# Optimization experiments

Hardware: AMD Instinct MI355X
Metric: run time of the kernel (lower is better)

Reference implementation:

```python
"""Interleaved hybrid backbone for a diffusion / flow-matching generator over latent tokens.

Layer i uses token mixer (i mod 2): 0 = bidirectional Conformer convolution module,
1 = bidirectional multi-scale retention (RetNet, chunkwise-recurrent form). Every layer is
followed by a dense SwiGLU FFN. All sub-layers are pre-RMSNorm with adaLN modulation
(shift, scale, gate from SiLU(c) for latent tokens, SiLU(c_ctx) for context tokens) and plain
residual adds; one final RMSNorm on the latent stream.

The context sequence is an un-noised prefix of the same trunk (same weights). Context tokens
read only context tokens; latent tokens read all context tokens and all latent tokens:
  * convolution module: context and latent are two separate sequences (zero padding each);
  * retention: one context scan per direction, and each latent scan starts from its own
    direction's final context state.

Inputs:  x (BATCH, SEQ, D_MODEL), c (BATCH, D_MODEL), ctx (BATCH, CTX_LEN, D_MODEL),
         c_ctx (D_MODEL,), plus per-layer parameters stacked along a leading layer axis.
Output:  latent stream (BATCH, SEQ, D_MODEL).
"""
import jax, jax.numpy as jnp
from jax import lax

D_MODEL = 1024
BATCH = 1
SEQ = 16384
DEPTH = 4

CTX_LEN = 256
GRID_W = 64
N_MIXERS = 2
CONV_KERNEL = 31
CONV_PAD = CONV_KERNEL // 2
RET_HEADS = 4
RET_DK = D_MODEL // RET_HEADS
RET_DV = 2 * RET_DK
RET_QK_W = RET_HEADS * RET_DK
RET_V_W = RET_HEADS * RET_DV
RET_IN_W = 2 * RET_QK_W + 3 * RET_V_W
RET_CHUNK = 128
ROPE_BASE = 10000.0
D_FF = -(-8 * D_MODEL // (3 * 256)) * 256
NORM_EPS = 1e-6
LN_EPS = 1e-5


def rms_norm(x, g):
    xf = x.astype(jnp.float32)
    y = xf * lax.rsqrt(jnp.mean(jnp.square(xf), axis=-1, keepdims=True) + NORM_EPS)
    return y.astype(x.dtype) * g


def layer_norm(x, g, b):
    xf = x.astype(jnp.float32)
    mu = jnp.mean(xf, axis=-1, keepdims=True)
    var = jnp.mean(jnp.square(xf - mu), axis=-1, keepdims=True)
    return ((xf - mu) * lax.rsqrt(var + LN_EPS)).astype(x.dtype) * g + b


def swiglu(h, w_in, w_out):
    gt, up = jnp.split(h @ w_in, 2, axis=-1)
    return (jax.nn.silu(gt) * up) @ w_out


def conv_module(h, pw1_w, pw1_b, dw_w, dw_b, ln_g, ln_b, pw2_w, pw2_b):
    """Conformer convolution module on one sequence h (B, T, D)."""
    a, gt = jnp.split(h @ pw1_w + pw1_b, 2, axis=-1)
    u = a * jax.nn.sigmoid(gt)
    u = lax.conv_general_dilated(
        u, dw_w[:, None, :].astype(u.dtype), window_strides=(1,),
        padding=[(CONV_PAD, CONV_PAD)], dimension_numbers=("NWC", "WIO", "NWC"),
        feature_group_count=D_MODEL) + dw_b
    u = jax.nn.silu(layer_norm(u, ln_g, ln_b))
    return u @ pw2_w + pw2_b


def axial_rope(n_rows):
    """2D axial rotary tables (T, RET_DK): first half of dims rotates by row, second by column."""
    row = jnp.repeat(jnp.arange(n_rows, dtype=jnp.float32), GRID_W)
    col = jnp.tile(jnp.arange(GRID_W, dtype=jnp.float32), n_rows)
    quarter = RET_DK // 4
    inv = ROPE_BASE ** (-jnp.arange(quarter, dtype=jnp.float32) / quarter)
    ar = row[:, None] * inv
    ac = col[:, None] * inv
    ang = jnp.concatenate([ar, ar, ac, ac], axis=-1)
    return jnp.cos(ang), jnp.sin(ang)


def apply_rope(t, cos, sin):
    r1, r2, c1, c2 = jnp.split(t, 4, axis=-1)
    rot = jnp.concatenate([-r2, r1, -c2, c1], axis=-1)
    return t * cos[None, :, None, :].astype(t.dtype) + rot * sin[None, :, None, :].astype(t.dtype)


def retention_scan(q, k, v, gamma, state0):
    """Chunkwise-recurrent retention. q, k: (B, H, T, DK); v: (B, H, T, DV); gamma: (H,);
    state0: (B, H, DK, DV) float32. Returns outputs (B, H, T, DV) float32 and final state."""
    b, h, t, _ = q.shape
    n = t // RET_CHUNK

    def chunks(a):
        return jnp.moveaxis(a.astype(jnp.float32).reshape(b, h, n, RET_CHUNK, a.shape[-1]), 2, 0)

    log_g = jnp.log(gamma.astype(jnp.float32))
    idx = jnp.arange(RET_CHUNK, dtype=jnp.float32)
    rel = idx[:, None] - idx[None, :]
    decay_intra = jnp.where(rel >= 0, jnp.exp(jnp.maximum(rel, 0.0)[None] * log_g[:, None, None]), 0.0)
    q_decay = jnp.exp((idx + 1.0)[None, :] * log_g[:, None])
    k_decay = jnp.exp((RET_CHUNK - 1.0 - idx)[None, :] * log_g[:, None])
    chunk_decay = jnp.exp(RET_CHUNK * log_g)[:, None, None]

    def step(state, qkv):
        qc, kc, vc = qkv
        scores = jnp.einsum('bhid,bhjd->bhij', qc, kc) * decay_intra
        out = (jnp.einsum('bhij,bhjv->bhiv', scores, vc)
               + jnp.einsum('bhid,bhdv->bhiv', qc, state) * q_decay[None, :, :, None])
        state = state * chunk_decay + jnp.einsum('bhjd,bhjv->bhdv', kc * k_decay[None, :, :, None], vc)
        return state, out

    state, out = lax.scan(step, state0, (chunks(q), chunks(k), chunks(v)))
    out = jnp.moveaxis(out, 0, 2).reshape(b, h, t, -1)
    return out, state


def head_norm(y):
    y = y * lax.rsqrt(jnp.mean(jnp.square(y), axis=-1, keepdims=True) + NORM_EPS)
    b, h, t, dv = y.shape
    return y.transpose(0, 2, 1, 3).reshape(b, t, h * dv)


def retention_mixer(h_lat, h_ctx, w_in, log2_eps, w_out, cos, sin, need_ctx_out):
    """Bidirectional multi-scale retention with context prefix state carry-over."""
    gamma = 1.0 - jnp.exp2(log2_eps.astype(jnp.float32))

    def project(h, rope):
        b, t, _ = h.shape
        q, k, v, gf, gb = jnp.split(
            h @ w_in, [RET_QK_W, 2 * RET_QK_W, 2 * RET_QK_W + RET_V_W, 2 * RET_QK_W + 2 * RET_V_W], axis=-1)
        q = q.reshape(b, t, RET_HEADS, RET_DK)
        k = k.reshape(b, t, RET_HEADS, RET_DK)
        if rope:
            q = apply_rope(q, cos, sin)
            k = apply_rope(k, cos, sin)
        k = k * (RET_DK ** -0.5)
        v = v.reshape(b, t, RET_HEADS, RET_DV)
        heads = lambda a: a.transpose(0, 2, 1, 3)
        return heads(q), heads(k), heads(v), gf, gb

    flip = lambda a: jnp.flip(a, axis=2)
    q_c, k_c, v_c, gf_c, gb_c = project(h_ctx, False)
    q_l, k_l, v_l, gf_l, gb_l = project(h_lat, True)
    zero = jnp.zeros((h_lat.shape[0], RET_HEADS, RET_DK, RET_DV), jnp.float32)

    yf_c, s_f = retention_scan(q_c, k_c, v_c, gamma[0], zero)
    yb_c, s_b = retention_scan(flip(q_c), flip(k_c), flip(v_c), gamma[1], zero)
    yf_l, _ = retention_scan(q_l, k_l, v_l, gamma[0], s_f)
    yb_l, _ = retention_scan(flip(q_l), flip(k_l), flip(v_l), gamma[1], s_b)

    def merge(yf, yb, gf, gb):
        y = jax.nn.silu(gf) * head_norm(yf).astype(gf.dtype) + jax.nn.silu(gb) * head_norm(yb).astype(gb.dtype)
        return y @ w_out

    out_lat = merge(yf_l, flip(yb_l), gf_l, gb_l)
    out_ctx = merge(yf_c, flip(yb_c), gf_c, gb_c) if need_ctx_out else None
    return out_lat, out_ctx


def setup_inputs(seed: int = 0) -> dict:
    key = jax.random.key(seed)
    ks = jax.random.split(key, 24)
    n_conv = (DEPTH + N_MIXERS - 1) // N_MIXERS
    n_ret = DEPTH // N_MIXERS
    nrm = lambda k, shape, fan_in, s=1.0: jax.random.normal(k, shape, jnp.float32) * (s * fan_in ** -0.5)
    gain = lambda k, shape: 1.0 + 0.02 * jax.random.normal(k, shape, jnp.float32)
    bias = lambda k, shape: 0.02 * jax.random.normal(k, shape, jnp.float32)
    log2_eps = (-5.0 - jnp.arange(RET_HEADS, dtype=jnp.float32))[None, None, :] \
        + 0.1 * jax.random.normal(ks[17], (n_ret, 2, RET_HEADS), jnp.float32)
    return {
        "x": jax.random.normal(ks[0], (BATCH, SEQ, D_MODEL), jnp.float32),
        "c": jax.random.normal(ks[1], (BATCH, D_MODEL), jnp.float32),
        "ctx": jax.random.normal(ks[2], (BATCH, CTX_LEN, D_MODEL), jnp.float32),
        "c_ctx": jax.random.normal(ks[3], (D_MODEL,), jnp.float32),
        "mod_w": nrm(ks[4], (DEPTH, D_MODEL, 6 * D_MODEL), D_MODEL, 0.5),
        "mod_b": bias(ks[5], (DEPTH, 6 * D_MODEL)),
        "norm1_g": gain(ks[6], (DEPTH, D_MODEL)),
        "norm2_g": gain(ks[7], (DEPTH, D_MODEL)),
        "conv_pw1_w": nrm(ks[8], (n_conv, D_MODEL, 2 * D_MODEL), D_MODEL),
        "conv_pw1_b": bias(ks[9], (n_conv, 2 * D_MODEL)),
        "conv_dw_w": nrm(ks[10], (n_conv, CONV_KERNEL, D_MODEL), CONV_KERNEL),
        "conv_dw_b": bias(ks[11], (n_conv, D_MODEL)),
        "conv_ln_g": gain(ks[12], (n_conv, D_MODEL)),
        "conv_ln_b": bias(ks[13], (n_conv, D_MODEL)),
        "conv_pw2_w": nrm(ks[14], (n_conv, D_MODEL, D_MODEL), D_MODEL),
        "conv_pw2_b": bias(ks[15], (n_conv, D_MODEL)),
        "ret_w_in": nrm(ks[16], (n_ret, D_MODEL, RET_IN_W), D_MODEL),
        "ret_log2_eps": log2_eps,
        "ret_w_out": nrm(ks[18], (n_ret, RET_V_W, D_MODEL), RET_V_W),
        "ffn_w_in": nrm(ks[19], (DEPTH, D_MODEL, 2 * D_FF), D_MODEL),
        "ffn_w_out": nrm(ks[20], (DEPTH, D_FF, D_MODEL), D_FF),
        "final_norm_g": gain(ks[21], (D_MODEL,)),
    }


def reference(x, c, ctx, c_ctx, mod_w, mod_b, norm1_g, norm2_g,
              conv_pw1_w, conv_pw1_b, conv_dw_w, conv_dw_b, conv_ln_g, conv_ln_b, conv_pw2_w, conv_pw2_b,
              ret_w_in, ret_log2_eps, ret_w_out, ffn_w_in, ffn_w_out, final_norm_g):
    n_tok = x.shape[1]
    ROWS = n_tok // GRID_W
    cos, sin = axial_rope(ROWS)
    silu_c = jax.nn.silu(c)[:, None, :]
    silu_cc = jax.nn.silu(c_ctx)
    ctx_s = ctx

    for i in range(DEPTH):
        last = i == DEPTH - 1
        j = i // N_MIXERS
        m_lat = jnp.split(silu_c @ mod_w[i] + mod_b[i], 6, axis=-1)
        m_ctx = jnp.split(silu_cc @ mod_w[i] + mod_b[i], 6, axis=-1)
        h_lat = rms_norm(x, norm1_g[i]) * (1 + m_lat[1]) + m_lat[0]

        if i % N_MIXERS == 0:
            conv_args = (conv_pw1_w[j], conv_pw1_b[j], conv_dw_w[j], conv_dw_b[j],
                         conv_ln_g[j], conv_ln_b[j], conv_pw2_w[j], conv_pw2_b[j])
            y_lat = conv_module(h_lat, *conv_args)
            if not last:
                h_ctx = rms_norm(ctx_s, norm1_g[i]) * (1 + m_ctx[1]) + m_ctx[0]
                y_ctx = conv_module(h_ctx, *conv_args)
        else:
            h_ctx = rms_norm(ctx_s, norm1_g[i]) * (1 + m_ctx[1]) + m_ctx[0]
            y_lat, y_ctx = retention_mixer(h_lat, h_ctx, ret_w_in[j], ret_log2_eps[j], ret_w_out[j],
                                           cos, sin, not last)

        x = x + m_lat[2] * y_lat
        x = x + m_lat[5] * swiglu(rms_norm(x, norm2_g[i]) * (1 + m_lat[4]) + m_lat[3], ffn_w_in[i], ffn_w_out[i])
        if not last:
            ctx_s = ctx_s + m_ctx[2] * y_ctx
            ctx_s = ctx_s + m_ctx[5] * swiglu(rms_norm(ctx_s, norm2_g[i]) * (1 + m_ctx[4]) + m_ctx[3],
                                              ffn_w_in[i], ffn_w_out[i])

    return rms_norm(x, final_norm_g)
```

## Files before the change

### kernel.hip

```cpp
#include <hip/hip_runtime.h>
#include <cstdio>
#include <cstdint>
#include <utility>

#ifndef ONE_LAUNCH
#define ONE_LAUNCH 1
#endif

typedef unsigned short bf16_t;
typedef short bf16x8 __attribute__((ext_vector_type(8)));
typedef float f32x4 __attribute__((ext_vector_type(4)));
typedef float f32x2 __attribute__((ext_vector_type(2)));
typedef unsigned u32x2 __attribute__((ext_vector_type(2)));
typedef unsigned u32x4 __attribute__((ext_vector_type(4)));
typedef __bf16 bf16x2_t __attribute__((ext_vector_type(2)));
typedef short s16x4 __attribute__((ext_vector_type(4)));
#define LAS __attribute__((address_space(3)))

constexpr int D = 1024, T = 16384, TC = 256, R = T + TC, NH = 4, DK = 256, DV = 512, QKW = 1024, VW = 2048, INW = 8192, DFF = 2816, FF2 = 5632, CK = 31, DEPTH = 4;
constexpr int NSLOT = 33;
constexpr float NORM_EPS = 1e-6f, LN_EPS = 1e-5f;

constexpr size_t MiB = 1u << 20, KiB = 1u << 10;
constexpr size_t WS_CTL = 0, CTL_ZERO_BYTES = 1 * MiB;
// ... 23 lines not shown

__device__ __forceinline__ unsigned pk2(float lo, float hi) { f32x2 v = {lo, hi}; bf16x2_t b = __builtin_convertvector(v, bf16x2_t); return __builtin_bit_cast(unsigned, b); }
__device__ __forceinline__ float bflo(unsigned u) { return __uint_as_float(u << 16); }
__device__ __forceinline__ float bfhi(unsigned u) { return __uint_as_float(u & 0xffff0000u); }
__device__ __forceinline__ float sigmf(float x) { return __builtin_amdgcn_rcpf(1.f + __builtin_amdgcn_exp2f(-1.4426950408889634f * x)); }
__device__ __forceinline__ float siluf(float x) { return x * sigmf(x); }
__device__ __forceinline__ float wave_sum63(float v) {
    v += __builtin_bit_cast(float, __builtin_amdgcn_update_dpp(0, __builtin_bit_cast(int, v), 0xB1, 0xF, 0xF, false));
    v += __builtin_bit_cast(float, __builtin_amdgcn_update_dpp(0, __builtin_bit_cast(int, v), 0x4E, 0xF, 0xF, false));
    v += __builtin_bit_cast(float, __builtin_amdgcn_update_dpp(0, __builtin_bit_cast(int, v), 0x141, 0xF, 0xF, false));
    v += __builtin_bit_cast(float, __builtin_amdgcn_update_dpp(0, __builtin_bit_cast(int, v), 0x140, 0xF, 0xF, false));
    v += __builtin_bit_cast(float, __builtin_amdgcn_update_dpp(0, __builtin_bit_cast(int, v), 0x142, 0xA, 0xF, false));
    v += __builtin_bit_cast(float, __builtin_amdgcn_update_dpp(0, __builtin_bit_cast(int, v), 0x143, 0xC, 0xF, false));
    return v;
}
__device__ __forceinline__ int perm_glu(int n, int H) { if (n < H) return 32 * (n >> 4) + (n & 15); const int n2 = n - H; return 32 * (n2 >> 4) + 16 + (n2 & 15); }
__device__ __forceinline__ int perm_win(int n) {
    if (n >= 2 * QKW) return n;
    const int part = n >> 10, hn = n & 1023, h = hn >> 8, d = hn & 255, quarter = d >> 6, idx = d & 63;
    const int Gp = (quarter >> 1) * 4 + (idx >> 4), i = (quarter & 1) * 16 + (idx & 15);
    return part * 1024 + h * 256 + 32 * Gp + i;
}
__device__ __forceinline__ int perm_any(int mode, int n, int H) { return mode == 0 ? n : (mode == 1 ? perm_glu(n, H) : perm_win(n)); }

struct Args { const float* in[22]; float* out; unsigned char* ws; int ph_lo, ph_hi; };

struct Ctx {
    LAS unsigned char* lds;
    int tid, lane, wave, G, bid;
    const float* const* in; float* out; unsigned char* ws;
};

// ... 68 lines not shown
            *(u32x4*)(P.WT + (size_t)perm_any(P.pmode, P.n0 + n, P.H) * P.K + P.k0 + 8 * c) = o; }
        asm volatile("s_waitcnt lgkmcnt(0)" ::: "memory");
        P = Pn; have = havn;
#pragma unroll
        for (int q = 0; q < 8; ++q) v[q] = vn[q];
    }
}

__device__ __forceinline__ float row_rs(const float* stats, int row, int fq) {
    const f32x4 p = *(const f32x4*)(stats + (size_t)row * 16 + 4 * fq);
    float s = (p[0] + p[1]) + (p[2] + p[3]);
    s += __shfl_xor(s, 16); s += __shfl_xor(s, 32);
    return 1.0f / sqrtf(s * (1.0f / 1024.0f) + NORM_EPS);
}
struct EpiGLU {
    static constexpr bool STATS = false, NEEDRS = true;
    unsigned char* ws; int cvoff  , cvstride  , outoff  , ldo, act;
    float* stats;
    __device__ __forceinline__ float row_begin(int row, int fq) const { return row_rs((const float*)(ws + WS_STATS), row, fq); }
    __device__ __forceinline__ float item(int row, int colp, f32x4 v0, f32x4 v1, float rs) const {
        const float* cv = (const float*)ws + cvoff + (row < T ? 0 : cvstride);
        const f32x4 ca = *(const f32x4*)(cv + colp), cg = *(const f32x4*)(cv + colp + 16);
        float o[4];
#pragma unroll
        for (int e = 0; e < 4; ++e) { const float a = rs * v0[e] + ca[e], g = rs * v1[e] + cg[e]; o[e] = act == 0 ? a * sigmf(g) : siluf(a) * g; }
        const int oc = (colp >> 5) * 16 + (colp & 15);
        u32x2 w; w.x = pk2(o[0], o[1]); w.y = pk2(o[2], o[3]);
        *(u32x2*)((bf16_t*)(ws + outoff) + (size_t)row * ldo + oc) = w;
        return 0.f;
    }
};
struct EpiRes {
    static constexpr bool STATS = true, NEEDRS = false;
    unsigned char* ws; float* xl; const float* xin  ; const float* cin  ; const float* bias;
    int mgoff  , snoff  ;
    float* stats;
    __device__ __forceinline__ float row_begin(int, int) const { return 1.f; }
    __device__ __forceinline__ float item(int row, int colp, f32x4 v0, f32x4 v1, float) const {
        const bool lat = row < T;
        float* xr = lat ? xl + (size_t)row * 1024 : (float*)(ws + WS_XCTX) + (size_t)(row - T) * 1024;
        const float* xi = lat ? xin + (size_t)row * 1024 : cin + (size_t)(row - T) * 1024;
        const float* mg = (const float*)ws + mgoff + (lat ? 0 : 6144); const float* sn = (const float*)ws + snoff + (lat ? 0 : 1024);
        bf16_t* xs = (bf16_t*)(ws + WS_XS);
        float ss = 0.f;
#pragma unroll
        for (int hlf = 0; hlf < 2; ++hlf) {
            const int c = colp + 16 * hlf; const f32x4 v = hlf ? v1 : v0;
            const f32x4 xo = *(const f32x4*)(xi + c), m4 = *(const f32x4*)(mg + c);
            f32x4 b4 = {0.f, 0.f, 0.f, 0.f}; if (bias) b4 = *(const f32x4*)(bias + c);
            const f32x4 xn = xo + m4 * (v + b4);
            *(f32x4*)(xr + c) = xn;
            ss += (xn[0] * xn[0] + xn[1] * xn[1]) + (xn[2] * xn[2] + xn[3] * xn[3]);
            if (snoff >= 0) { const f32x4 s4 = *(const f32x4*)(sn + c); u32x2 w; w.x = pk2(xn[0] * s4[0], xn[1] * s4[1]); w.y = pk2(xn[2] * s4[2], xn[3] * s4[3]);
                *(u32x2*)(xs + (size_t)row * 1024 + c) = w; }
        }
        return ss;
    }
};
struct EpiWin {
    static constexpr bool STATS = false, NEEDRS = true;
    unsigned char* ws; int cvoff;
    float* stats;
    __device__ __forceinline__ float row_begin(int row, int fq) const { return row_rs((const float*)(ws + WS_STATS), row, fq); }
    __device__ __forceinline__ float item(int row, int colp, f32x4 v0, f32x4 v1, float rs) const {
        const float* cv = (const float*)ws + cvoff + (row < T ? 0 : 8192);
        const f32x4 c0 = *(const f32x4*)(cv + colp), c1 = *(const f32x4*)(cv + colp + 16);
        f32x4 a = v0 * rs + c0, b = v1 * rs + c1;
        if (colp < 2048) {
            if (row < T) {
                const int Gp = (colp >> 5) & 7, idx0 = 16 * (Gp & 3) + (colp & 15);
                const int ti = (Gp >> 2) ? 256 + (row & 63) : (row >> 6);
                const f32x4 cs = *(const f32x4*)((const float*)(ws + WS_TABC) + ti * 64 + idx0), sn = *(const f32x4*)((const float*)(ws + WS_TABS) + ti * 64 + idx0);
                const f32x4 o1 = a * cs - b * sn, o2 = b * cs + a * sn; a = o1; b = o2;
            }
            bf16_t* dst = (bf16_t*)(ws + WS_Q);
            if (colp >= 1024) { dst = (bf16_t*)(ws + WS_K); a = a * 0.0625f; b = b * 0.0625f; }
            const int c = colp & 1023;
            u32x2 w; w.x = pk2(a[0], a[1]); w.y = pk2(a[2], a[3]); *(u32x2*)(dst + (size_t)row * 1024 + c) = w;
            w.x = pk2(b[0], b[1]); w.y = pk2(b[2], b[3]); *(u32x2*)(dst + (size_t)row * 1024 + c + 16) = w;
        } else if (colp < 4096) {
            const int c = colp - 2048;
            bf16_t* vt = (bf16_t*)(ws + WS_VT);
#pragma unroll
            for (int e = 0; e < 4; ++e) { vt[(size_t)(c + e) * R + row] = (bf16_t)(pk2(a[e], 0.f) & 0xffffu); vt[(size_t)(c + 16 + e) * R + row] = (bf16_t)(pk2(b[e], 0.f) & 0xffffu); }
        } else {
            bf16_t* dst = (bf16_t*)(ws + (colp < 6144 ? WS_GF : WS_GB)); const int c = (colp - 4096) & 2047;
            u32x2 w; w.x = pk2(a[0], a[1]); w.y = pk2(a[2], a[3]); *(u32x2*)(dst + (size_t)row * 2048 + c) = w;
            w.x = pk2(b[0], b[1]); w.y = pk2(b[2], b[3]); *(u32x2*)(dst + (size_t)row * 2048 + c + 16) = w;
        }
        return 0.f;
    }
};

namespace pg8 {
#define PG8_LAS __attribute__((address_space(3)))
typedef unsigned short bf16_t;
typedef short bf16x8 __attribute__((ext_vector_type(8)));
typedef float f32x4 __attribute__((ext_vector_type(4)));
typedef unsigned u32x4 __attribute__((ext_vector_type(4)));
constexpr int BM = 256, BK = 64, HALF = 128, HTB = HALF * BK * 2  , STAGE_BYTES = 8 * HTB, NXCD = 8, WGM = 8;

__host__ __device__ __forceinline__ int lds_byte(int r, int c) { const int st = (r >> 4) * 2 + (c >> 5), rr = r & 15, cc = c & 31, ob = rr * 64 + cc * 2; return st * 1024 + (ob ^ (((ob >> 9) & 1) << 5)); }
__host__ __device__ __forceinline__ void stage_rc(int b, int& R, int& C) { const int st = b / 1024, sb = b % 1024, swz = sb ^ (((sb >> 9) & 1) << 5); R = (st >> 1) * 16 + swz / 64; C = (st & 1) * 32 + (swz % 64) / 2; }
// ... 5 lines not shown
struct StaticOrder {
    int nM, nN, nwg, G, c;
    __host__ __device__ void init(int M, int N, int G_, int c_) { nM = M / BM; nN = N / BM; nwg = nM * nN; G = G_; c = c_; }
    __host__ __device__ bool next(int i, Unit& u) const {
        const long L = (long)i * G + c; if (L >= nwg) return false;
        int wgid = (int)L; { const int q = nwg / NXCD, r = nwg % NXCD, xcd = wgid % NXCD, off = wgid / NXCD; wgid = (xcd < r ? xcd * (q + 1) : r * (q + 1) + (xcd - r) * q) + off; }
        const int nig = WGM * nN, gid = wgid / nig, fm = gid * WGM, gsz = (nM - fm) < WGM ? (nM - fm) : WGM;
        u.pm = fm + ((wgid % nig) % gsz); u.pn = (wgid % nig) / gsz; return true;
    }
    __device__ __forceinline__ void a_ready(const Unit&) const {}
    __device__ __forceinline__ void done(const Unit&) const {}
};

template <class Epi, class Sched, bool ALIGN_EPI = false, bool SP2 = false, bool SWAPMMA = false>
__device__ __forceinline__ void gemm_phase(PG8_LAS unsigned char* lds, const Gemm g, const Sched& S, const Epi& E) {
    const int tid = threadIdx.x, wid = __builtin_amdgcn_readfirstlane(tid >> 6), lane = tid & 63, wr = wid >> 2, wc = wid & 3, fr = lane & 15, fq = lane >> 4;
    const int K = g.K, nt = K / BK;
    unsigned voffA[2], voffB[2];
#pragma unroll
    for (int i = 0; i < 2; ++i) { int R, C; stage_rc(tid * 16 + i * 8192, R, C); const int Rb = Epi::PERM ? ((R & ~31) + perm32(R & 31)) : R;
        voffA[i] = (unsigned)(R * K + C) * 2u; voffB[i] = (unsigned)(Rb * K + C) * 2u; }
    const size_t kstep = (size_t)(BK * 2);
    const size_t hstep = (size_t)HALF * K * 2;
    const size_t tstep = 2 * hstep;
    const unsigned ldsw = (unsigned)wid * 1024u;
    const int aoff = lds_byte(wr * 64 + fr, fq * 8), boff = lds_byte(wc * 32 + fr, fq * 8);
#define PG8_SA(b, h) (((b) * 2 + (h)) * HTB)
#define PG8_SB(b, h) ((4 + (b) * 2 + (h)) * HTB)
#define PG8_STAGE(bufoff, gbase, voff) do { _Pragma("unroll") for (int _i = 0; _i < 2; ++_i) \
        __builtin_amdgcn_global_load_lds((const unsigned*)((const char*)(gbase) + (voff)[_i]), (PG8_LAS unsigned*)(lds + (bufoff) + ldsw + _i * 8192), 16, 0, 0); } while (0)
#define PG8_LDA(dst, b, h) do { _Pragma("unroll") for (int m = 0; m < 4; ++m) _Pragma("unroll") for (int k = 0; k < 2; ++k) dst[m][k] = *(const PG8_LAS bf16x8*)(lds + PG8_SA(b, h) + aoff + m * 2048 + k * 1024); } while (0)
// ... 98 lines not shown
#undef PG8_SCHED
}
}

template <class E0> struct EpiAdapt {
    static constexpr bool PERM = false, AFTER_DRAIN = false;
    E0 e; int col_base;
    __device__ __forceinline__ void operator()(const pg8::f32x4 (&acc)[2][2][4][2], const pg8::Unit& u, int wr, int wc, int fr, int fq) const {
#pragma unroll
        for (int ai = 0; ai < 2; ++ai)
#pragma unroll
            for (int m = 0; m < 4; ++m) {
                const int row = u.pm * 256 + ai * 128 + wr * 64 + m * 16 + fr;
                const float rs = e.row_begin(row, fq);
                float ss = 0.f;
#pragma unroll
                for (int bj = 0; bj < 2; ++bj) ss += e.item(row, col_base + u.pn * 256 + bj * 128 + wc * 32 + 4 * fq, acc[ai][bj][m][0], acc[ai][bj][m][1], rs);
                if constexpr (E0::STATS) { ss += __shfl_xor(ss, 16); ss += __shfl_xor(ss, 32); if (fq == 0) e.stats[(size_t)row * 16 + (col_base >> 6) + u.pn * 4 + wc] = ss; }
            }
    }
};
struct EpiResBig {
    static constexpr bool PERM = false, AFTER_DRAIN = false;
    EpiRes e;
    __device__ __forceinline__ void operator()(const pg8::f32x4 (&acc)[2][2][4][2], const pg8::Unit& u, int wr, int wc, int fr, int fq) const {
        const float* mg = (const float*)e.ws + e.mgoff; const float* sn = (const float*)e.ws + e.snoff;
        bf16_t* xs = (bf16_t*)(e.ws + WS_XS);
        const int colb = u.pn * 256 + wc * 32 + 4 * fq;
#pragma unroll
        for (int aq = 0; aq < 4; ++aq) {
            const int ai = aq >> 1, mh = aq & 1;
            const int rowb = u.pm * 256 + ai * 128 + wr * 64 + fr + 32 * mh;
// ... 391 lines not shown
            *(LAS u32x4*)(Qs + row * QP + 8 * ch) = *(const u32x4*)(Q + (size_t)(i0 + row) * 1024 + h * 256 + 8 * ch); }
        __syncthreads();
#pragma unroll 1
        for (int dir = 0; dir < 2; ++dir) {
            int lane_o = C.lane; asm volatile("" : "+v"(lane_o));
            const int fr = lane_o & 15, fq = lane_o >> 4;
            const float gam = 1.0f - exp2f(C.in[17][(j * 2 + dir) * 4 + h]); const float L = log2f(gam);
            f32x4 acc[MT][4];
#pragma unroll
            for (int mt = 0; mt < MT; ++mt)
#pragma unroll
                for (int nt = 0; nt < 4; ++nt) acc[mt][nt] = (f32x4){0.f, 0.f, 0.f, 0.f};
            const int kb_lo = dir == 0 ? 4 * g : bl, kb_hi = dir == 0 ? bl : gend - 1;
            const bf16_t* sb = Scp + ((size_t)((slot * 4 + h) * 2 + dir) * 512) * 256 + (size_t)(64 * w + 16 * (fr >> 2) + (fr & 3)) * 256 + 8 * fq;
#pragma unroll 1
            for (int kq = 0; kq < 4; ++kq) {
                bf16x8 sf[2][4];
#pragma unroll
                for (int k2 = 0; k2 < 2; ++k2)
#pragma unroll
                    for (int nt = 0; nt < 4; ++nt) sf[k2][nt] = *(const bf16x8*)(sb + (size_t)(4 * nt) * 256 + 32 * (2 * kq + k2));
#pragma unroll
                for (int k2 = 0; k2 < 2; ++k2)
#pragma unroll
                    for (int mt = 0; mt < MT; ++mt) { const bf16x8 qf = *(const LAS bf16x8*)(Qs + (16 * mt + fr) * QP + 32 * (2 * kq + k2) + 8 * fq);
#pragma unroll
                        for (int nt = 0; nt < 4; ++nt) acc[mt][nt] = __builtin_amdgcn_mfma_f32_16x16x32_bf16(sf[k2][nt], qf, acc[mt][nt], 0, 0, 0); }
            }
#pragma unroll
            for (int mt = 0; mt < MT; ++mt) {
                const int il = il0 + 16 * mt + fr;
                const int ex = dir == 0 ? il - 512 * g + 1 : gend * 128 - il;
                const float qd = __builtin_amdgcn_exp2f(L * (float)ex);
#pragma unroll
                for (int nt = 0; nt < 4; ++nt) acc[mt][nt] = acc[mt][nt] * qd;
            }
#pragma unroll 1
            for (int kb = kb_lo; kb <= (PV == 2 ? kb_lo - 1 : kb_hi); ++kb) {
                const int j0 = base + 128 * kb;
                {
                    bf16x8 kf[8];
                    const bf16_t* k1 = Kb + (size_t)(j0 + 16 * w + fr) * 1024 + h * 256 + 8 * fq;
#pragma unroll
                    for (int ks = 0; ks < 8; ++ks) kf[ks] = *(const bf16x8*)(k1 + 32 * ks);
                    f32x4 sc[MT];
#pragma unroll
                    for (int mt = 0; mt < MT; ++mt) sc[mt] = (f32x4){0.f, 0.f, 0.f, 0.f};
#pragma unroll
                    for (int ks = 0; ks < 8; ++ks) {
#pragma unroll
                        for (int mt = 0; mt < MT; ++mt) { const bf16x8 qf = *(const LAS bf16x8*)(Qs + (16 * mt + fr) * QP + 32 * ks + 8 * fq);
                            sc[mt] = __builtin_amdgcn_mfma_f32_16x16x32_bf16(kf[ks], qf, sc[mt], 0, 0, 0); }
                        __builtin_amdgcn_sched_barrier(0);
// ... 144 lines not shown
}
__device__ __forceinline__ void phase_final(Ctx& C) {
    const float* stats = (const float*)(C.ws + WS_STATS);
    for (int row = C.bid * 8 + C.wave; row < T; row += C.G * 8) {
        float s = C.lane < 16 ? stats[(size_t)row * 16 + C.lane] : 0.f;
#pragma unroll
        for (int off = 1; off < 64; off <<= 1) s += __shfl_xor(s, off);
        const float r = 1.0f / sqrtf(s * (1.f / 1024.f) + NORM_EPS);
        float* xr = C.out + (size_t)row * 1024;
#pragma unroll
        for (int jj = 0; jj < 4; ++jj) { const int k = 4 * C.lane + 256 * jj; const f32x4 v = *(const f32x4*)(xr + k), g = *(const f32x4*)(C.in[21] + k); *(f32x4*)(xr + k) = v * r * g; }
    }
}

constexpr int NPHASE = 31;
__device__ __forceinline__ void run_phase(Ctx& C, int ph) {
    const int i = (ph - 2) / 7, sub = (ph - 2) % 7, j = i >> 1; const bool conv = (i & 1) == 0;
    const bool last = i == DEPTH - 1;
    float* stats = (float*)(C.ws + WS_STATS);
    const bf16_t* xs = (const bf16_t*)(C.ws + WS_XS);
    constexpr int F_MODV = (int)(WS_MODV / 4), F_S1 = (int)(WS_S1 / 4), F_S2 = (int)(WS_S2 / 4), F_CVA = (int)(WS_CVA / 4), F_CVF = (int)(WS_CVF / 4);
    if (sub == 0) {
        if (conv) { EpiGLU E{C.ws, F_CVA + (i * 2) * 8192, 8192, (int)WS_U, 1024, 0, stats}; gemm_both(C, xs, (const bf16_t*)(C.ws + WS_WA), T, 2048, 1024, E, 0, 8); }
        else {
            EpiWin E{C.ws, F_CVA + (i * 2) * 8192, stats};
            const bf16_t* WA = (const bf16_t*)(C.ws + WS_WA);
            gemm_both(C, xs, WA, T, 8192, 1024, E, 0, 0, 0, 8);
            { pg8::Gemm g{xs, WA + (size_t)2048 * 1024, T, 2048, 1024}; pg8::StaticOrder S; S.init(T, 2048, C.G, C.bid); EpiVt EV{C.ws, F_CVA + (i * 2) * 8192};
              pg8::gemm_phase<EpiVt, pg8::StaticOrder, true, true, true>(C.lds, g, S, EV); }
            gemm_both(C, xs, WA, T, 8192, 1024, E, last ? 4 : 0, last ? 16 : 32, 16, 32);
        }
    } else if (sub == 5) {
        EpiGLU E{C.ws, F_CVF + (i * 2) * FF2, FF2, (int)WS_H, DFF, 1, stats}; gemm_both(C, xs, (const bf16_t*)(C.ws + WS_WF1), last ? T : R, FF2, 1024, E, 0, 0);
        if (!last) { __syncthreads(); relane(C); prep_layer(C, i + 1, 5, C.G == 256 ? 150 : 0); }
    } else {
        const bool f2 = sub == 6;
        const int mgoff = F_MODV + (i * 2) * 6144 + (f2 ? 5120 : 2048);
        const int snoff = f2 ? (last ? -1 : F_S1 + ((i + 1) * 2) * 1024) : F_S2 + (i * 2) * 1024;
        const float* bias = (!f2 && conv) ? C.in[15] + j * 1024 : nullptr;
        const bf16_t* A = (const bf16_t*)(C.ws + (f2 ? WS_H : (conv ? WS_A2 : WS_GF)));
        const bf16_t* Bt = (const bf16_t*)(C.ws + (f2 ? WS_WF2 : WS_WA2));
        const int K = f2 ? DFF : (conv ? 1024 : 2048);
        const bool first = (i == 0 && !f2);
        EpiRes E{C.ws, C.out, first ? C.in[0] : (const float*)C.out, first ? C.in[2] : (const float*)(C.ws + WS_XCTX), bias, mgoff, snoff, stats};
        { pg8::Gemm g{A, Bt, T, 1024, K}; pg8::StaticOrder S; S.init(T, 1024, C.G, C.bid); EpiResBig EB{E};
          pg8::gemm_phase<EpiResBig, pg8::StaticOrder, true, true>(C.lds, g, S, EB); }
        if (!last) { __syncthreads(); relane(C); sgemm_small(C, A, Bt, T, R - T, 1024, K, E, 0, 4); }
// ... 63 lines not shown
constexpr int MISC_OFF = 131072 + 320;
constexpr int CW_BAR = 4096;

#ifndef PROBE_DUP
#define PROBE_DUP 0
#endif
#if ONE_LAUNCH
template <int PH> __device__ __forceinline__ void phase_body(Ctx& C) {
    constexpr int i = (PH - 2) / 7, sub = (PH - 2) % 7, j = i >> 1; constexpr bool conv = (i & 1) == 0;
    if (PH == 0) phase_p0(C);
    else if (PH == 1) phase_p1(C);
    else if (PH == 30) phase_final(C);
    else if (sub == 1) { if (i > 0) { prep_layer(C, i, 2, 0); __syncthreads(); } if (conv) dwconv_phase(C, j); else ugemm_phase(C, j); }
    else if (sub == 2) prefix_phase(C, j);
    else if (sub == 3) readout_phase(C, j, i == DEPTH - 1);
    else run_phase(C, PH);
}
template <int PH> __device__ __forceinline__ void one_phase(Ctx& C, const Args& args, const XcdBarrier& bar) {
    if (PH < args.ph_lo || PH >= args.ph_hi) return;
    constexpr int i = (PH - 2) / 7, sub = (PH - 2) % 7; constexpr bool conv = (i & 1) == 0;
    if (PH >= 2 && PH < 30) { if ((sub == 2 || sub == 3) && conv) return; }
    if (PH > args.ph_lo) xcd_barrier(bar);
    relane(C);
    phase_body<PH>(C);
    constexpr bool dup = ((PH >= 2 && PH < 30) && (((PROBE_DUP & 1) && (sub == 0 || sub == 5)) || ((PROBE_DUP & 2) && sub == 1 && !conv) || ((PROBE_DUP & 4) && sub == 1 && conv))) || ((PROBE_DUP & 16) && PH < 2);
    if constexpr (dup) { xcd_barrier(bar); phase_body<PH>(C); }
}
template <int... PHS> __device__ __forceinline__ void all_phases(Ctx& C, const Args& args, const XcdBarrier& bar, std::integer_sequence<int, PHS...>) { (one_phase<PHS>(C, args, bar), ...); }
__global__ void __launch_bounds__(512, 2) mega_kernel(Args args) {
    extern __shared__ __attribute__((aligned(16))) unsigned char lds_raw[];
    Ctx C;
    C.lds = (LAS unsigned char*)lds_raw; C.tid = threadIdx.x; C.lane = C.tid & 63; C.wave = __builtin_amdgcn_readfirstlane(C.tid >> 6); C.G = gridDim.x; C.bid = blockIdx.x;
    C.in = args.in; C.out = args.out; C.ws = args.ws;
    volatile LAS unsigned* MISC = (volatile LAS unsigned*)(C.lds + MISC_OFF);
    if (C.tid < 32) MISC[C.tid] = 0u;
    __syncthreads();
    XcdBarrier bar = xcd_barrier_post((unsigned*)(C.ws + WS_CTL) + CW_BAR, MISC + 8);
// ... 5 lines not shown
template <int KIND>
__global__ void __launch_bounds__(512, 2) phase_kernel(Args args) {
    extern __shared__ __attribute__((aligned(16))) unsigned char lds_raw[];
    Ctx C;
    C.lds = (LAS unsigned char*)lds_raw; C.tid = threadIdx.x; C.lane = C.tid & 63; C.wave = __builtin_amdgcn_readfirstlane(C.tid >> 6); C.G = gridDim.x; C.bid = blockIdx.x;
    C.in = args.in; C.out = args.out; C.ws = args.ws;
    const int ph = args.ph_lo;
    if (KIND == 0) phase_p0(C);
    else if (KIND == 1) phase_p1(C);
    else if (KIND == 30) phase_final(C);
    else {
        const int i = (ph - 2) / 7, j = i >> 1; const bool conv = (i & 1) == 0;
        if (KIND == 2) prefix_phase(C, j);
        else if (KIND == 4) { if (i > 0) { prep_layer(C, i, 2, 0); __syncthreads(); } if (conv) dwconv_phase(C, j); else ugemm_phase(C, j); }
        else if (KIND == 5) readout_phase(C, j, i == DEPTH - 1);
        else run_phase(C, ph);
    }
}

#endif
#ifndef PROBE_RD
#define PROBE_RD 0
#endif
#if PROBE_RD
__global__ void __launch_bounds__(512, 2) probe_read_kernel(Args args) {
    extern __shared__ __attribute__((aligned(16))) unsigned char lds_raw[];
    Ctx C;
    C.lds = (LAS unsigned char*)lds_raw; C.tid = threadIdx.x; C.lane = C.tid & 63; C.wave = __builtin_amdgcn_readfirstlane(C.tid >> 6); C.G = gridDim.x; C.bid = blockIdx.x;
    C.in = args.in; C.out = args.out; C.ws = args.ws;
    readout_phase<PROBE_RD>(C, 1, true);
}
#endif
extern "C" void kernel_launch(void* const* d_in, const int* in_sizes, int n_in, void* d_out, int out_size, void* d_ws, size_t ws_size, hipStream_t stream) {
    static int grid = 0;
    if (grid == 0) {
        if (n_in != 22 || out_size != T * D || ws_size < WS_END + (PROBE_RD ? 20 * MiB : 0)) { fprintf(stderr, "kernel_launch: unexpected problem (n_in %d out %d ws %zu, need %zu)\n", n_in, out_size, ws_size, (size_t)WS_END); grid = -1; return; }
        int dev = 0, cus = 0;
        if (hipGetDevice(&dev) != hipSuccess || hipDeviceGetAttribute(&cus, hipDeviceAttributeMultiprocessorCount, dev) != hipSuccess) { grid = -1; return; }
        bool ok = true;
#if !ONE_LAUNCH
        ok &= hipFuncSetAttribute((const void*)phase_kernel<0>, hipFuncAttributeMaxDynamicSharedMemorySize, LDS_BYTES) == hipSuccess;
        ok &= hipFuncSetAttribute((const void*)phase_kernel<1>, hipFuncAttributeMaxDynamicSharedMemorySize, LDS_BYTES) == hipSuccess;
        ok &= hipFuncSetAttribute((const void*)phase_kernel<2>, hipFuncAttributeMaxDynamicSharedMemorySize, LDS_BYTES) == hipSuccess;
        ok &= hipFuncSetAttribute((const void*)phase_kernel<3>, hipFuncAttributeMaxDynamicSharedMemorySize, LDS_BYTES) == hipSuccess;
        ok &= hipFuncSetAttribute((const void*)phase_kernel<4>, hipFuncAttributeMaxDynamicSharedMemorySize, LDS_BYTES) == hipSuccess;
        ok &= hipFuncSetAttribute((const void*)phase_kernel<5>, hipFuncAttributeMaxDynamicSharedMemorySize, LDS_BYTES) == hipSuccess;
        ok &= hipFuncSetAttribute((const void*)phase_kernel<30>, hipFuncAttributeMaxDynamicSharedMemorySize, LDS_BYTES) == hipSuccess;
#endif
#if ONE_LAUNCH
        ok &= hipFuncSetAttribute((const void*)mega_kernel, hipFuncAttributeMaxDynamicSharedMemorySize, LDS_BYTES) == hipSuccess;
#endif
        if (!ok) { fprintf(stderr, "kernel_launch: hipFuncSetAttribute failed\n"); grid = -1; return; }
        grid = cus > 0 ? cus : 256;
    }
    if (grid < 0) return;
    Args a{};
    for (int i = 0; i < 22; ++i) a.in[i] = (const float*)d_in[i];
    a.out = (float*)d_out; a.ws = (unsigned char*)d_ws;
#if ONE_LAUNCH
// ... 2 lines not shown
    hipLaunchKernelGGL(mega_kernel, dim3(grid), dim3(512), LDS_BYTES, stream, a);
    return;
#endif
#if !ONE_LAUNCH
    for (int ph = 0; ph < NPHASE; ++ph) {
        const int i = (ph - 2) / 7, sub = (ph - 2) % 7;
        if (ph >= 2 && ph < 30) { if ((sub == 2 || sub == 3) && (i & 1) == 0) continue; }
        a.ph_lo = ph; a.ph_hi = ph + 1;
        const dim3 g(grid), b(512);
        if (ph == 0) hipLaunchKernelGGL(phase_kernel<0>, g, b, LDS_BYTES, stream, a);
        else if (ph == 1) hipLaunchKernelGGL(phase_kernel<1>, g, b, LDS_BYTES, stream, a);
        else if (ph == 30) hipLaunchKernelGGL(phase_kernel<30>, g, b, LDS_BYTES, stream, a);
        else if (sub == 2) hipLaunchKernelGGL(phase_kernel<2>, g, b, LDS_BYTES, stream, a);
        else if (sub == 1) hipLaunchKernelGGL(phase_kernel<4>, g, b, LDS_BYTES, stream, a);
        else if (sub == 3) hipLaunchKernelGGL(phase_kernel<5>, g, b, LDS_BYTES, stream, a);
        else hipLaunchKernelGGL(phase_kernel<3>, g, b, LDS_BYTES, stream, a);
#ifdef PROBE_G
        if (ph == 30) { Args a2 = a; a2.ph_lo = PROBE_G; a2.ph_hi = PROBE_G + 1; hipLaunchKernelGGL(phase_kernel<3>, g, b, LDS_BYTES, stream, a2); }
#endif
#if PROBE_RD
        if (ph == 30) { hipFuncSetAttribute((const void*)probe_read_kernel, hipFuncAttributeMaxDynamicSharedMemorySize, LDS_BYTES); hipLaunchKernelGGL(probe_read_kernel, g, b, LDS_BYTES, stream, a); }
#endif
        {   const bool conv = (i & 1) == 0;
            const bool dup = ((ph >= 2 && ph < 30) && (((PROBE_DUP & 1) && (sub == 0 || sub == 5)) || ((PROBE_DUP & 2) && sub == 1 && !conv) || ((PROBE_DUP & 4) && sub == 1 && conv))) || ((PROBE_DUP & 16) && ph < 2);
            if (dup) {
                if (ph == 0) hipLaunchKernelGGL(phase_kernel<0>, g, b, LDS_BYTES, stream, a);
                else if (ph == 1) hipLaunchKernelGGL(phase_kernel<1>, g, b, LDS_BYTES, stream, a);
                else if (sub == 2) hipLaunchKernelGGL(phase_kernel<2>, g, b, LDS_BYTES, stream, a);
                else if (sub == 1) hipLaunchKernelGGL(phase_kernel<4>, g, b, LDS_BYTES, stream, a);
                else hipLaunchKernelGGL(phase_kernel<3>, g, b, LDS_BYTES, stream, a);
            } }
    }
#endif
}
```

Measured before the change: 3.529 ms.

## Widen GEMM epilogue stores via permuted column layouts and specialize phases by template

Changes the GLU and retention-projection output column permutations so each lane writes 16-byte contiguous bf16 chunks instead of two 8-byte stores, adding a paired-epilogue path for the GLU. The phase dispatch is specialized at compile time per sub-phase kind (conv, retention, FFN, other), and the per-phase ph_lo/ph_hi runtime check is dropped in the one-launch path. These changes target store efficiency and branch/register pressure in the mega-kernel. The risk is that downstream readers must agree with the new permuted layouts.

```diff
diff --git a/kernel.hip b/kernel.hip
--- a/kernel.hip
+++ b/kernel.hip
@@ -61,8 +61,9 @@
     v += __builtin_bit_cast(float, __builtin_amdgcn_update_dpp(0, __builtin_bit_cast(int, v), 0x143, 0xC, 0xF, false));
     return v;
 }
-__device__ __forceinline__ int perm_glu(int n, int H) { if (n < H) return 32 * (n >> 4) + (n & 15); const int n2 = n - H; return 32 * (n2 >> 4) + 16 + (n2 & 15); }
+__device__ __forceinline__ int perm_glu(int n, int H) { const int g = n >= H ? 16 : 0, oc = n >= H ? n - H : n; return 256 * (oc >> 7) + 128 * ((oc >> 2) & 1) + 32 * ((oc >> 5) & 3) + 4 * ((oc >> 3) & 3) + (oc & 3) + g; }
 __device__ __forceinline__ int perm_win(int n) {
+    if (n >= 4 * QKW) { const int c = n & 31; return (n & ~31) + 16 * ((c >> 2) & 1) + 4 * (c >> 3) + (c & 3); }
     if (n >= 2 * QKW) return n;
     const int part = n >> 10, hn = n & 1023, h = hn >> 8, d = hn & 255, quarter = d >> 6, idx = d & 63;
     const int Gp = (quarter >> 1) * 4 + (idx >> 4), i = (quarter & 1) * 16 + (idx & 15);
@@ -161,7 +162,7 @@
     return 1.0f / sqrtf(s * (1.0f / 1024.0f) + NORM_EPS);
 }
 struct EpiGLU {
-    static constexpr bool STATS = false, NEEDRS = true;
+    static constexpr bool STATS = false, NEEDRS = true, PAIR2 = true;
     unsigned char* ws; int cvoff  , cvstride  , outoff  , ldo, act;
     float* stats;
     __device__ __forceinline__ float row_begin(int row, int fq) const { return row_rs((const float*)(ws + WS_STATS), row, fq); }
@@ -171,14 +172,25 @@
         float o[4];
 #pragma unroll
         for (int e = 0; e < 4; ++e) { const float a = rs * v0[e] + ca[e], g = rs * v1[e] + cg[e]; o[e] = act == 0 ? a * sigmf(g) : siluf(a) * g; }
-        const int oc = (colp >> 5) * 16 + (colp & 15);
+        const int oc = 128 * (colp >> 8) + 32 * ((colp >> 5) & 3) + 8 * ((colp >> 2) & 3) + 4 * ((colp >> 7) & 1);
         u32x2 w; w.x = pk2(o[0], o[1]); w.y = pk2(o[2], o[3]);
         *(u32x2*)((bf16_t*)(ws + outoff) + (size_t)row * ldo + oc) = w;
         return 0.f;
     }
+    __device__ __forceinline__ void item2(int row, int colp, f32x4 a0, f32x4 g0, f32x4 a1, f32x4 g1, float rs) const {
+        const float* cv = (const float*)ws + cvoff + (row < T ? 0 : cvstride);
+        const f32x4 ca0 = *(const f32x4*)(cv + colp), cg0 = *(const f32x4*)(cv + colp + 16), ca1 = *(const f32x4*)(cv + colp + 128), cg1 = *(const f32x4*)(cv + colp + 144);
+        float o[8];
+#pragma unroll
+        for (int e = 0; e < 4; ++e) { const float a = rs * a0[e] + ca0[e], g = rs * g0[e] + cg0[e]; o[e] = act == 0 ? a * sigmf(g) : siluf(a) * g;
+                                      const float b = rs * a1[e] + ca1[e], h = rs * g1[e] + cg1[e]; o[4 + e] = act == 0 ? b * sigmf(h) : siluf(b) * h; }
+        const int oc = 128 * (colp >> 8) + 32 * ((colp >> 5) & 3) + 8 * ((colp >> 2) & 3);
+        u32x4 w; w.x = pk2(o[0], o[1]); w.y = pk2(o[2], o[3]); w.z = pk2(o[4], o[5]); w.w = pk2(o[6], o[7]);
+        *(u32x4*)((bf16_t*)(ws + outoff) + (size_t)row * ldo + oc) = w;
+    }
 };
 struct EpiRes {
-    static constexpr bool STATS = true, NEEDRS = false;
+    static constexpr bool STATS = true, NEEDRS = false, PAIR2 = false;
     unsigned char* ws; float* xl; const float* xin  ; const float* cin  ; const float* bias;
     int mgoff  , snoff  ;
     float* stats;
@@ -205,7 +217,7 @@
     }
 };
 struct EpiWin {
-    static constexpr bool STATS = false, NEEDRS = true;
+    static constexpr bool STATS = false, NEEDRS = true, PAIR2 = false;
     unsigned char* ws; int cvoff;
     float* stats;
     __device__ __forceinline__ float row_begin(int row, int fq) const { return row_rs((const float*)(ws + WS_STATS), row, fq); }
@@ -222,18 +234,16 @@
             }
             bf16_t* dst = (bf16_t*)(ws + WS_Q);
             if (colp >= 1024) { dst = (bf16_t*)(ws + WS_K); a = a * 0.0625f; b = b * 0.0625f; }
-            const int c = colp & 1023;
-            u32x2 w; w.x = pk2(a[0], a[1]); w.y = pk2(a[2], a[3]); *(u32x2*)(dst + (size_t)row * 1024 + c) = w;
-            w.x = pk2(b[0], b[1]); w.y = pk2(b[2], b[3]); *(u32x2*)(dst + (size_t)row * 1024 + c + 16) = w;
+            const int cp = colp & 1023, c = (cp & ~31) + 2 * (cp & 31);
+            u32x4 w; w.x = pk2(a[0], a[1]); w.y = pk2(a[2], a[3]); w.z = pk2(b[0], b[1]); w.w = pk2(b[2], b[3]); *(u32x4*)(dst + (size_t)row * 1024 + c) = w;
         } else if (colp < 4096) {
             const int c = colp - 2048;
             bf16_t* vt = (bf16_t*)(ws + WS_VT);
 #pragma unroll
             for (int e = 0; e < 4; ++e) { vt[(size_t)(c + e) * R + row] = (bf16_t)(pk2(a[e], 0.f) & 0xffffu); vt[(size_t)(c + 16 + e) * R + row] = (bf16_t)(pk2(b[e], 0.f) & 0xffffu); }
         } else {
-            bf16_t* dst = (bf16_t*)(ws + (colp < 6144 ? WS_GF : WS_GB)); const int c = (colp - 4096) & 2047;
-            u32x2 w; w.x = pk2(a[0], a[1]); w.y = pk2(a[2], a[3]); *(u32x2*)(dst + (size_t)row * 2048 + c) = w;
-            w.x = pk2(b[0], b[1]); w.y = pk2(b[2], b[3]); *(u32x2*)(dst + (size_t)row * 2048 + c + 16) = w;
+            bf16_t* dst = (bf16_t*)(ws + (colp < 6144 ? WS_GF : WS_GB)); const int cp = (colp - 4096) & 2047, c = (cp & ~31) + 2 * (cp & 31);
+            u32x4 w; w.x = pk2(a[0], a[1]); w.y = pk2(a[2], a[3]); w.z = pk2(b[0], b[1]); w.w = pk2(b[2], b[3]); *(u32x4*)(dst + (size_t)row * 2048 + c) = w;
         }
         return 0.f;
     }
@@ -269,7 +279,8 @@
 
 template <class Epi, class Sched, bool ALIGN_EPI = false, bool SP2 = false, bool SWAPMMA = false>
 __device__ __forceinline__ void gemm_phase(PG8_LAS unsigned char* lds, const Gemm g, const Sched& S, const Epi& E) {
-    const int tid = threadIdx.x, wid = __builtin_amdgcn_readfirstlane(tid >> 6), lane = tid & 63, wr = wid >> 2, wc = wid & 3, fr = lane & 15, fq = lane >> 4;
+    int tid = threadIdx.x; asm volatile("" : "+v"(tid));
+    const int wid = __builtin_amdgcn_readfirstlane(tid >> 6), lane = tid & 63, wr = wid >> 2, wc = wid & 3, fr = lane & 15, fq = lane >> 4;
     const int K = g.K, nt = K / BK;
     unsigned voffA[2], voffB[2];
 #pragma unroll
@@ -398,8 +409,11 @@
                 const int row = u.pm * 256 + ai * 128 + wr * 64 + m * 16 + fr;
                 const float rs = e.row_begin(row, fq);
                 float ss = 0.f;
-#pragma unroll
-                for (int bj = 0; bj < 2; ++bj) ss += e.item(row, col_base + u.pn * 256 + bj * 128 + wc * 32 + 4 * fq, acc[ai][bj][m][0], acc[ai][bj][m][1], rs);
+                if constexpr (E0::PAIR2) e.item2(row, col_base + u.pn * 256 + wc * 32 + 4 * fq, acc[ai][0][m][0], acc[ai][0][m][1], acc[ai][1][m][0], acc[ai][1][m][1], rs);
+                else {
+#pragma unroll
+                    for (int bj = 0; bj < 2; ++bj) ss += e.item(row, col_base + u.pn * 256 + bj * 128 + wc * 32 + 4 * fq, acc[ai][bj][m][0], acc[ai][bj][m][1], rs);
+                }
                 if constexpr (E0::STATS) { ss += __shfl_xor(ss, 16); ss += __shfl_xor(ss, 32); if (fq == 0) e.stats[(size_t)row * 16 + (col_base >> 6) + u.pn * 4 + wc] = ss; }
             }
     }
@@ -821,7 +835,7 @@
             const int kb_lo = dir == 0 ? 4 * g : bl, kb_hi = dir == 0 ? bl : gend - 1;
             const bf16_t* sb = Scp + ((size_t)((slot * 4 + h) * 2 + dir) * 512) * 256 + (size_t)(64 * w + 16 * (fr >> 2) + (fr & 3)) * 256 + 8 * fq;
 #pragma unroll 1
-            for (int kq = 0; kq < 4; ++kq) {
+            for (int kq = 0; kq < (PV == 5 ? 0 : 4); ++kq) {
                 bf16x8 sf[2][4];
 #pragma unroll
                 for (int k2 = 0; k2 < 2; ++k2)
@@ -843,7 +857,7 @@
                 for (int nt = 0; nt < 4; ++nt) acc[mt][nt] = acc[mt][nt] * qd;
             }
 #pragma unroll 1
-            for (int kb = kb_lo; kb <= (PV == 2 ? kb_lo - 1 : kb_hi); ++kb) {
+            for (int kb = kb_lo; kb <= ((PV == 2 || PV == 5) ? kb_lo - 1 : kb_hi); ++kb) {
                 const int j0 = base + 128 * kb;
                 {
                     bf16x8 kf[8];
@@ -1018,14 +1032,15 @@
 }
 
 constexpr int NPHASE = 31;
+template <int SK  >
 __device__ __forceinline__ void run_phase(Ctx& C, int ph) {
     const int i = (ph - 2) / 7, sub = (ph - 2) % 7, j = i >> 1; const bool conv = (i & 1) == 0;
     const bool last = i == DEPTH - 1;
     float* stats = (float*)(C.ws + WS_STATS);
     const bf16_t* xs = (const bf16_t*)(C.ws + WS_XS);
     constexpr int F_MODV = (int)(WS_MODV / 4), F_S1 = (int)(WS_S1 / 4), F_S2 = (int)(WS_S2 / 4), F_CVA = (int)(WS_CVA / 4), F_CVF = (int)(WS_CVF / 4);
-    if (sub == 0) {
-        if (conv) { EpiGLU E{C.ws, F_CVA + (i * 2) * 8192, 8192, (int)WS_U, 1024, 0, stats}; gemm_both(C, xs, (const bf16_t*)(C.ws + WS_WA), T, 2048, 1024, E, 0, 8); }
+    if constexpr (SK == 0 || SK == 1) {
+        if constexpr (SK == 0) { EpiGLU E{C.ws, F_CVA + (i * 2) * 8192, 8192, (int)WS_U, 1024, 0, stats}; gemm_both(C, xs, (const bf16_t*)(C.ws + WS_WA), T, 2048, 1024, E, 0, 8); }
         else {
             EpiWin E{C.ws, F_CVA + (i * 2) * 8192, stats};
             const bf16_t* WA = (const bf16_t*)(C.ws + WS_WA);
@@ -1034,7 +1049,7 @@
               pg8::gemm_phase<EpiVt, pg8::StaticOrder, true, true, true>(C.lds, g, S, EV); }
             gemm_both(C, xs, WA, T, 8192, 1024, E, last ? 4 : 0, last ? 16 : 32, 16, 32);
         }
-    } else if (sub == 5) {
+    } else if constexpr (SK == 2) {
         EpiGLU E{C.ws, F_CVF + (i * 2) * FF2, FF2, (int)WS_H, DFF, 1, stats}; gemm_both(C, xs, (const bf16_t*)(C.ws + WS_WF1), last ? T : R, FF2, 1024, E, 0, 0);
         if (!last) { __syncthreads(); relane(C); prep_layer(C, i + 1, 5, C.G == 256 ? 150 : 0); }
     } else {
@@ -1128,13 +1143,12 @@
     else if (sub == 1) { if (i > 0) { prep_layer(C, i, 2, 0); __syncthreads(); } if (conv) dwconv_phase(C, j); else ugemm_phase(C, j); }
     else if (sub == 2) prefix_phase(C, j);
     else if (sub == 3) readout_phase(C, j, i == DEPTH - 1);
-    else run_phase(C, PH);
+    else run_phase<(sub == 0 ? (conv ? 0 : 1) : (sub == 5 ? 2 : 3))>(C, PH);
 }
 template <int PH> __device__ __forceinline__ void one_phase(Ctx& C, const Args& args, const XcdBarrier& bar) {
-    if (PH < args.ph_lo || PH >= args.ph_hi) return;
     constexpr int i = (PH - 2) / 7, sub = (PH - 2) % 7; constexpr bool conv = (i & 1) == 0;
     if (PH >= 2 && PH < 30) { if ((sub == 2 || sub == 3) && conv) return; }
-    if (PH > args.ph_lo) xcd_barrier(bar);
+    if (PH > 0) xcd_barrier(bar);
     relane(C);
     phase_body<PH>(C);
     constexpr bool dup = ((PH >= 2 && PH < 30) && (((PROBE_DUP & 1) && (sub == 0 || sub == 5)) || ((PROBE_DUP & 2) && sub == 1 && !conv) || ((PROBE_DUP & 4) && sub == 1 && conv))) || ((PROBE_DUP & 16) && PH < 2);
@@ -1170,7 +1184,10 @@
         if (KIND == 2) prefix_phase(C, j);
         else if (KIND == 4) { if (i > 0) { prep_layer(C, i, 2, 0); __syncthreads(); } if (conv) dwconv_phase(C, j); else ugemm_phase(C, j); }
         else if (KIND == 5) readout_phase(C, j, i == DEPTH - 1);
-        else run_phase(C, ph);
+        else if (KIND == 31) run_phase<0>(C, ph);
+        else if (KIND == 32) run_phase<1>(C, ph);
+        else if (KIND == 33) run_phase<2>(C, ph);
+        else run_phase<3>(C, ph);
     }
 }
 
@@ -1198,7 +1215,10 @@
         ok &= hipFuncSetAttribute((const void*)phase_kernel<0>, hipFuncAttributeMaxDynamicSharedMemorySize, LDS_BYTES) == hipSuccess;
         ok &= hipFuncSetAttribute((const void*)phase_kernel<1>, hipFuncAttributeMaxDynamicSharedMemorySize, LDS_BYTES) == hipSuccess;
         ok &= hipFuncSetAttribute((const void*)phase_kernel<2>, hipFuncAttributeMaxDynamicSharedMemorySize, LDS_BYTES) == hipSuccess;
-        ok &= hipFuncSetAttribute((const void*)phase_kernel<3>, hipFuncAttributeMaxDynamicSharedMemorySize, LDS_BYTES) == hipSuccess;
+        ok &= hipFuncSetAttribute((const void*)phase_kernel<31>, hipFuncAttributeMaxDynamicSharedMemorySize, LDS_BYTES) == hipSuccess;
+        ok &= hipFuncSetAttribute((const void*)phase_kernel<32>, hipFuncAttributeMaxDynamicSharedMemorySize, LDS_BYTES) == hipSuccess;
+        ok &= hipFuncSetAttribute((const void*)phase_kernel<33>, hipFuncAttributeMaxDynamicSharedMemorySize, LDS_BYTES) == hipSuccess;
+        ok &= hipFuncSetAttribute((const void*)phase_kernel<34>, hipFuncAttributeMaxDynamicSharedMemorySize, LDS_BYTES) == hipSuccess;
         ok &= hipFuncSetAttribute((const void*)phase_kernel<4>, hipFuncAttributeMaxDynamicSharedMemorySize, LDS_BYTES) == hipSuccess;
         ok &= hipFuncSetAttribute((const void*)phase_kernel<5>, hipFuncAttributeMaxDynamicSharedMemorySize, LDS_BYTES) == hipSuccess;
         ok &= hipFuncSetAttribute((const void*)phase_kernel<30>, hipFuncAttributeMaxDynamicSharedMemorySize, LDS_BYTES) == hipSuccess;
@@ -1231,21 +1251,25 @@
         else if (sub == 2) hipLaunchKernelGGL(phase_kernel<2>, g, b, LDS_BYTES, stream, a);
         else if (sub == 1) hipLaunchKernelGGL(phase_kernel<4>, g, b, LDS_BYTES, stream, a);
         else if (sub == 3) hipLaunchKernelGGL(phase_kernel<5>, g, b, LDS_BYTES, stream, a);
-        else hipLaunchKernelGGL(phase_kernel<3>, g, b, LDS_BYTES, stream, a);
+        else { const bool cv_ = (i & 1) == 0; if (sub == 0) { if (cv_) hipLaunchKernelGGL(phase_kernel<31>, g, b, LDS_BYTES, stream, a); else hipLaunchKernelGGL(phase_kernel<32>, g, b, LDS_BYTES, stream, a); }
+               else if (sub == 5) hipLaunchKernelGGL(phase_kernel<33>, g, b, LDS_BYTES, stream, a); else hipLaunchKernelGGL(phase_kernel<34>, g, b, LDS_BYTES, stream, a); }
 #ifdef PROBE_G
-        if (ph == 30) { Args a2 = a; a2.ph_lo = PROBE_G; a2.ph_hi = PROBE_G + 1; hipLaunchKernelGGL(phase_kernel<3>, g, b, LDS_BYTES, stream, a2); }
+        if (ph == 30) { Args a2 = a; a2.ph_lo = PROBE_G; a2.ph_hi = PROBE_G + 1; const int i2 = (PROBE_G - 2) / 7, s2 = (PROBE_G - 2) % 7;
+            if (s2 == 0 && (i2 & 1) == 0) hipLaunchKernelGGL(phase_kernel<31>, g, b, LDS_BYTES, stream, a2); else if (s2 == 0) hipLaunchKernelGGL(phase_kernel<32>, g, b, LDS_BYTES, stream, a2); else hipLaunchKernelGGL(phase_kernel<33>, g, b, LDS_BYTES, stream, a2); }
 #endif
 #if PROBE_RD
         if (ph == 30) { hipFuncSetAttribute((const void*)probe_read_kernel, hipFuncAttributeMaxDynamicSharedMemorySize, LDS_BYTES); hipLaunchKernelGGL(probe_read_kernel, g, b, LDS_BYTES, stream, a); }
 #endif
         {   const bool conv = (i & 1) == 0;
-            const bool dup = ((ph >= 2 && ph < 30) && (((PROBE_DUP & 1) && (sub == 0 || sub == 5)) || ((PROBE_DUP & 2) && sub == 1 && !conv) || ((PROBE_DUP & 4) && sub == 1 && conv))) || ((PROBE_DUP & 16) && ph < 2);
+            const bool dup = ((ph >= 2 && ph < 30) && (((PROBE_DUP & 32) && sub == 0 && conv) || ((PROBE_DUP & 64) && sub == 0 && !conv) || ((PROBE_DUP & 128) && sub == 5) || ((PROBE_DUP & 1) && (sub == 0 || sub == 5)) || ((PROBE_DUP & 2) && sub == 1 && !conv) || ((PROBE_DUP & 4) && sub == 1 && conv))) || ((PROBE_DUP & 16) && ph < 2);
             if (dup) {
                 if (ph == 0) hipLaunchKernelGGL(phase_kernel<0>, g, b, LDS_BYTES, stream, a);
                 else if (ph == 1) hipLaunchKernelGGL(phase_kernel<1>, g, b, LDS_BYTES, stream, a);
                 else if (sub == 2) hipLaunchKernelGGL(phase_kernel<2>, g, b, LDS_BYTES, stream, a);
                 else if (sub == 1) hipLaunchKernelGGL(phase_kernel<4>, g, b, LDS_BYTES, stream, a);
-                else hipLaunchKernelGGL(phase_kernel<3>, g, b, LDS_BYTES, stream, a);
+                else if (sub == 0 && conv) hipLaunchKernelGGL(phase_kernel<31>, g, b, LDS_BYTES, stream, a);
+                else if (sub == 0) hipLaunchKernelGGL(phase_kernel<32>, g, b, LDS_BYTES, stream, a);
+                else hipLaunchKernelGGL(phase_kernel<33>, g, b, LDS_BYTES, stream, a);
             } }
     }
 #endif
```

Result: no change. 3.472 ms (-1.6%).
